# Optimization experiments

Hardware: AMD Instinct MI355X
Metric: run time of the kernel (lower is better)

Reference implementation:

```python
import jax, jax.numpy as jnp
from jax import lax
import numpy as np

D_MODEL = 1024
BATCH = 2
SEQ = 8192
DEPTH = 2
DEC_BATCH = 128
DEC_SEQ = 4
PAST_LEN = 8192
PAGE_SIZE = 128

N_EVEN = (DEPTH + 1) // 2
N_ODD = DEPTH // 2
N_MOD = 9
EPS = 1e-6
NEG = -1e30
GLA_HEADS = 4
GLA_DK = D_MODEL // 16
GLA_DV = D_MODEL // 8
GLA_GATE_RANK = 16
GLA_TAU = 16.0
GLA_CHUNK = 64
POOL_WINDOWS = (2, 4, 8, 16)
POOL_GROUP = D_MODEL // 8
POOL_WIDTH = len(POOL_WINDOWS) * POOL_GROUP
POOL_HIST = max(POOL_WINDOWS) - 1
MLA_HEADS = 8
MLA_Q_RANK = 3 * D_MODEL // 8
MLA_KV_RANK = D_MODEL // 4
MLA_NOPE = D_MODEL // 16
MLA_ROPE = D_MODEL // 32
MLA_V = D_MODEL // 16
MLA_SCALE = (MLA_NOPE + MLA_ROPE) ** -0.5
ROPE_BASE = 10000.0
Q_BLOCK = 128
CONV_WIDTH = 31
CONV_CH = D_MODEL // 2
CONV_HIST = CONV_WIDTH - 1
D_FF = 2816
EV_IN_SIZES = (GLA_HEADS * GLA_DK, GLA_HEADS * GLA_DK, GLA_HEADS * GLA_DV, GLA_HEADS * GLA_DV, GLA_GATE_RANK, POOL_WIDTH)
EV_IN = sum(EV_IN_SIZES)
EV_OUT = GLA_HEADS * GLA_DV + POOL_WIDTH
OD_IN_SIZES = (MLA_Q_RANK, MLA_KV_RANK, MLA_ROPE, 2 * CONV_CH)
OD_IN = sum(OD_IN_SIZES)
OD_OUT = MLA_HEADS * MLA_V + CONV_CH


def split_cols(z, sizes):
    idx = np.cumsum(sizes)[:-1].tolist()
    return jnp.split(z, idx, axis=-1)


def rmsnorm(x, g):
    xf = x.astype(jnp.float32)
    y = xf * lax.rsqrt(jnp.mean(xf * xf, axis=-1, keepdims=True) + EPS)
    return (y * g.astype(jnp.float32)).astype(x.dtype)


def layernorm(x, g, b):
    xf = x.astype(jnp.float32)
    mu = jnp.mean(xf, axis=-1, keepdims=True)
    var = jnp.mean(jnp.square(xf - mu), axis=-1, keepdims=True)
    y = (xf - mu) * lax.rsqrt(var + EPS)
    return (y * g.astype(jnp.float32) + b.astype(jnp.float32)).astype(x.dtype)


def rope(x, pos):
    half = x.shape[-1] // 2
    freqs = ROPE_BASE ** (-jnp.arange(half, dtype=jnp.float32) / half)
    ang = pos.astype(jnp.float32)[:, None] * freqs[None, :]
    shape = (pos.shape[0],) + (1,) * (x.ndim - 3) + (half,)
    cos = jnp.cos(ang).reshape(shape)
    sin = jnp.sin(ang).reshape(shape)
    xf = x.astype(jnp.float32)
    x1, x2 = xf[..., :half], xf[..., half:]
    return jnp.concatenate([x1 * cos - x2 * sin, x2 * cos + x1 * sin], axis=-1).astype(x.dtype)


def modulate(x, g, shift, scale):
    return rmsnorm(x, g) * (1.0 + scale[:, None, :]) + shift[:, None, :]


def swiglu(h, w1, w3, w2):
    return (jax.nn.silu(h @ w1) * (h @ w3)) @ w2


def gla_recurrence(q, k, v, log_a, s0):
    B, T, H, _ = q.shape
    DV = v.shape[-1]
    C = GLA_CHUNK if T % GLA_CHUNK == 0 else T
    n = T // C

    def chunks(t):
        return t.astype(jnp.float32).reshape(B, n, C, H, t.shape[-1]).transpose(1, 0, 3, 2, 4)

    causal = jnp.tril(jnp.ones((C, C), dtype=bool))

    def step(S, inp):
        qc, kc, vc, ac = inp
        b = jnp.cumsum(ac, axis=2)
        b_last = b[:, :, -1:, :]
        qi = qc * jnp.exp(b)
        ki = kc * jnp.exp(-b)
        att = jnp.where(causal, jnp.einsum('bhtk,bhsk->bhts', qi, ki), 0.0)
        o = jnp.einsum('bhtk,bhkv->bhtv', qi, S) + jnp.einsum('bhts,bhsv->bhtv', att, vc)
        S = jnp.exp(b_last)[:, :, 0, :, None] * S + jnp.einsum('bhsk,bhsv->bhkv', kc * jnp.exp(b_last - b), vc)
        return S, o

    S, o = lax.scan(step, s0.astype(jnp.float32), (chunks(q), chunks(k), chunks(v), chunks(log_a)))
    o = o.transpose(1, 0, 3, 2, 4).reshape(B, T, H, DV)
    return o.astype(v.dtype), S.astype(s0.dtype)


def pool_mix(u, hist, p0, pool_w, pool_scale):
    B, T, _ = u.shape
    L = POOL_HIST
    full = jnp.concatenate([hist, u], axis=1)
    cs = jnp.cumsum(full.astype(jnp.float32), axis=1)
    cs = jnp.concatenate([jnp.zeros((B, 1, POOL_WIDTH), jnp.float32), cs], axis=1)
    t = jnp.arange(T)
    means = []
    for g, w in enumerate(POOL_WINDOWS):
        sl = slice(g * POOL_GROUP, (g + 1) * POOL_GROUP)
        win = cs[:, L + 1:, sl] - cs[:, L + 1 - w:L + 1 - w + T, sl]
        cnt = jnp.minimum(p0 + t + 1, w).astype(jnp.float32)
        means.append(win / cnt[None, :, None])
    pooled = jnp.concatenate(means, axis=-1).astype(u.dtype) - u
    mixed = jnp.einsum('btgc,gcd->btgd', pooled.reshape(B, T, len(POOL_WINDOWS), POOL_GROUP), pool_w)
    return mixed.reshape(B, T, POOL_WIDTH) * pool_scale, full[:, -L:]


def even_mixer(h, s0, hist, p0, w_in, gate_w2, gate_b, out_norm, pool_w, pool_scale, w_out):
    B, T, _ = h.shape
    q, k, v, r, g_low, u = split_cols(h @ w_in, EV_IN_SIZES)
    log_a = jax.nn.log_sigmoid((g_low @ gate_w2 + gate_b).astype(jnp.float32)) / GLA_TAU
    hd = lambda t, d: t.reshape(B, T, GLA_HEADS, d)
    o, S = gla_recurrence(hd(q, GLA_DK) * (GLA_DK ** -0.5), hd(k, GLA_DK), hd(v, GLA_DV), hd(log_a, GLA_DK), s0)
    o = rmsnorm(o, out_norm.reshape(GLA_HEADS, GLA_DV)).reshape(B, T, GLA_HEADS * GLA_DV) * jax.nn.silu(r)
    pooled, hist_new = pool_mix(u, hist, p0, pool_w, pool_scale)
    y = jnp.concatenate([o, pooled], axis=-1) @ w_out
    return y, S, hist_new


def mla_scores(q_lat, q_rope, ckv, kr):
    s = jnp.einsum('bqhr,bkr->bhqk', q_lat, ckv, preferred_element_type=jnp.float32)
    s = s + jnp.einsum('bqhd,bkd->bhqk', q_rope, kr, preferred_element_type=jnp.float32)
    return s * MLA_SCALE


def mla_prompt(q_lat, q_rope, ckv, kr):
    B, T, H, R = q_lat.shape
    blk = Q_BLOCK if T % Q_BLOCK == 0 else T
    nb = T // blk
    kpos = jnp.arange(T)

    def one(args):
        ql, qr, qpos = args
        s = mla_scores(ql, qr, ckv, kr)
        s = jnp.where(kpos[None, :] <= qpos[:, None], s, NEG)
        p = jax.nn.softmax(s, axis=-1).astype(ckv.dtype)
        return jnp.einsum('bhqk,bkr->bqhr', p, ckv)

    to_blocks = lambda t: t.reshape((B, nb, blk) + t.shape[2:]).swapaxes(0, 1)
    out = lax.map(one, (to_blocks(q_lat), to_blocks(q_rope), kpos.reshape(nb, blk)))
    return out.swapaxes(0, 1).reshape(B, T, H, R)


def mla_sample(q_lat, q_rope, ckv, kr, past_ckv, past_kr):
    T = q_lat.shape[1]
    P = past_ckv.shape[1]
    s_past = mla_scores(q_lat, q_rope, past_ckv, past_kr)
    s_new = mla_scores(q_lat, q_rope, ckv, kr)
    s_new = jnp.where(jnp.tril(jnp.ones((T, T), dtype=bool)), s_new, NEG)
    p = jax.nn.softmax(jnp.concatenate([s_past, s_new], axis=-1), axis=-1).astype(ckv.dtype)
    return (jnp.einsum('bhqk,bkr->bqhr', p[..., :P], past_ckv)
            + jnp.einsum('bhqk,bkr->bqhr', p[..., P:], ckv))


def odd_mixer(h, conv_hist, p0, past, w_in, q_norm, w_uq, kv_norm, w_uk, w_uv,
              conv_w, conv_b, conv_norm_g, conv_norm_b, w_out):
    B, T, _ = h.shape
    cq, ckv_raw, kr_raw, glu = split_cols(h @ w_in, OD_IN_SIZES)
    pos = p0 + jnp.arange(T)
    q = (rmsnorm(cq, q_norm) @ w_uq).reshape(B, T, MLA_HEADS, MLA_NOPE + MLA_ROPE)
    q_nope, q_rope = q[..., :MLA_NOPE], rope(q[..., MLA_NOPE:], pos)
    q_lat = jnp.einsum('bthd,rhd->bthr', q_nope, w_uk)
    ckv = rmsnorm(ckv_raw, kv_norm)
    kr = rope(kr_raw, pos)
    if past is None:
        lat = mla_prompt(q_lat, q_rope, ckv, kr)
    else:
        lat = mla_sample(q_lat, q_rope, ckv, kr, past[0], past[1])
    attn = jnp.einsum('bthr,rhv->bthv', lat, w_uv).reshape(B, T, MLA_HEADS * MLA_V)
    a, gt = jnp.split(glu, 2, axis=-1)
    u = a * jax.nn.sigmoid(gt)
    full = jnp.concatenate([conv_hist, u], axis=1)
    cv = lax.conv_general_dilated(full, conv_w[:, None, :], window_strides=(1,), padding='VALID',
                                  dimension_numbers=('NWC', 'WIO', 'NWC'), feature_group_count=CONV_CH)
    cv = jax.nn.silu(layernorm(cv + conv_b, conv_norm_g, conv_norm_b))
    y = jnp.concatenate([attn, cv], axis=-1) @ w_out
    return y, ckv, kr, full[:, -CONV_HIST:]


def forward(x, c, p0, gla_init, pool_init, conv_init, mla_past, p):
    B = x.shape[0]
    new_gla, new_pool, new_ckv, new_kr, new_conv = [], [], [], [], []
    for layer in range(DEPTH):
        mod = (jax.nn.silu(c) @ p['ada_w'][layer] + p['ada_b'][layer]).reshape(B, N_MOD, D_MODEL)
        h = modulate(x, p['norm_g'][layer, 0], mod[:, 0], mod[:, 1])
        x = x + 0.5 * mod[:, 2][:, None, :] * swiglu(h, p['ffn_w1'][layer, 0], p['ffn_w3'][layer, 0], p['ffn_w2'][layer, 0])
        h = modulate(x, p['norm_g'][layer, 1], mod[:, 3], mod[:, 4])
        i = layer // 2
        if layer % 2 == 0:
            y, S, hist = even_mixer(h, gla_init[i], pool_init[i], p0, p['ev_w_in'][i], p['ev_gate_w2'][i], p['ev_gate_b'][i],
                                    p['ev_out_norm'][i], p['ev_pool_w'][i], p['ev_pool_scale'][i], p['ev_w_out'][i])
            new_gla.append(S)
            new_pool.append(hist)
        else:
            past = None if mla_past is None else mla_past[i]
            y, ckv, kr, chist = odd_mixer(h, conv_init[i], p0, past, p['od_w_in'][i], p['od_q_norm'][i], p['od_w_uq'][i],
                                          p['od_kv_norm'][i], p['od_w_uk'][i], p['od_w_uv'][i], p['od_conv_w'][i],
                                          p['od_conv_b'][i], p['od_conv_norm_g'][i], p['od_conv_norm_b'][i], p['od_w_out'][i])
            new_ckv.append(ckv)
            new_kr.append(kr)
            new_conv.append(chist)
        x = x + mod[:, 5][:, None, :] * y
        h = modulate(x, p['norm_g'][layer, 2], mod[:, 6], mod[:, 7])
        x = x + 0.5 * mod[:, 8][:, None, :] * swiglu(h, p['ffn_w1'][layer, 1], p['ffn_w3'][layer, 1], p['ffn_w2'][layer, 1])
    y = rmsnorm(x, p['final_norm'])
    return (y, jnp.stack(new_gla), jnp.stack(new_pool), jnp.stack(new_ckv), jnp.stack(new_kr), jnp.stack(new_conv))
# ... rest of the reference not shown
```

## Files before the change

### kernel.hip

```cpp
#include <hip/hip_runtime.h>
#include <cstdio>
#include <cstdint>
#define GAS __attribute__((address_space(1)))
#define LAS __attribute__((address_space(3)))
constexpr int DM = 1024, MP = 16384, MS = 512, MT = MP + MS, TP = 8192, NBAT = 130, FF = 2816;
constexpr int MODLD = 18432;
constexpr int ZE = 2304, ZO = 1792;
constexpr float QSCALE = 0.10206207261596577f * 1.4426950408889634f;
__device__ __forceinline__ int bidx(int row) { return row < MP ? (row >> 13) : 2 + ((row - MP) >> 2); }
__device__ __forceinline__ int posof(int row) { return row < MP ? (row & (TP - 1)) : TP + ((row - MP) & 3); }
__device__ __forceinline__ float bf2f(unsigned short b) { return __uint_as_float(((unsigned)b) << 16); }
__device__ __forceinline__ unsigned f2bf(float f) { unsigned u = __builtin_bit_cast(unsigned, f); return (u + 0x7fffu + ((u >> 16) & 1u)) >> 16; }
__device__ __forceinline__ unsigned pk2(float lo, float hi) { return f2bf(lo) | (f2bf(hi) << 16); }
__device__ __forceinline__ float sigmoidf_(float x) { return 1.0f / (1.0f + __expf(-x)); }
__device__ __forceinline__ float siluf_(float x) { return x / (1.0f + __expf(-x)); }
namespace pg8 {
#define PG8_LAS __attribute__((address_space(3)))
typedef unsigned short bf16_t;
typedef short bf16x8 __attribute__((ext_vector_type(8)));
typedef float f32x4 __attribute__((ext_vector_type(4)));
typedef unsigned u32x4 __attribute__((ext_vector_type(4)));
constexpr int BM = 256, BK = 64, HALF = 128, HTB = HALF * BK * 2  , STAGE_BYTES = 8 * HTB, NXCD = 8, WGM = 8;

__host__ __device__ __forceinline__ int lds_byte(int r, int c) { const int st = (r >> 4) * 2 + (c >> 5), rr = r & 15, cc = c & 31, ob = rr * 64 + cc * 2; return st * 1024 + (ob ^ (((ob >> 9) & 1) << 5)); }
__host__ __device__ __forceinline__ void stage_rc(int b, int& R, int& C) { const int st = b / 1024, sb = b % 1024, swz = sb ^ (((sb >> 9) & 1) << 5); R = (st >> 1) * 16 + swz / 64; C = (st & 1) * 32 + (swz % 64) / 2; }
__host__ __device__ __forceinline__ int perm32(int rho) { const int n = rho >> 4, i = rho & 15; return 8 * (i >> 2) + 4 * n + (i & 3); }

struct Unit { int pm, pn, koff; };
struct Gemm { const bf16_t* A; const bf16_t* Bt; int M, N, K, lda, ldb; };

struct StaticOrder {
    int nM, nN, nwg, G, c;
    __host__ __device__ void init(int M, int N, int G_, int c_) { nM = M / BM; nN = N / BM; nwg = nM * nN; G = G_; c = c_; }
    __host__ __device__ bool next(int i, Unit& u) const {
        const long L = (long)i * G + c; if (L >= nwg) return false;
        int wgid = (int)L; { const int q = nwg / NXCD, r = nwg % NXCD, xcd = wgid % NXCD, off = wgid / NXCD; wgid = (xcd < r ? xcd * (q + 1) : r * (q + 1) + (xcd - r) * q) + off; }
        const int nig = WGM * nN, gid = wgid / nig, fm = gid * WGM, gsz = (nM - fm) < WGM ? (nM - fm) : WGM;
        u.pm = fm + ((wgid % nig) % gsz); u.pn = (wgid % nig) / gsz; u.koff = 0; return true;
    }
    __device__ __forceinline__ void a_ready(const Unit&) const {}
    __device__ __forceinline__ void done(const Unit&) const {}
};
struct SplitKOrder {
    int pm0, nP, nN, nch, kc, G, c;
    __device__ bool next(int i, Unit& u) const { const int j = i * G + c; if (j >= nP * nN * nch) return false; const int ch = j % nch, t = j / nch; u.pn = t % nN; u.pm = pm0 + t / nN; u.koff = ch * kc; return true; }
    __device__ __forceinline__ void a_ready(const Unit&) const {}
    __device__ __forceinline__ void done(const Unit&) const {}
};

__device__ __forceinline__ unsigned cvt_pk_bf16(float lo, float hi) { unsigned r; asm volatile("v_cvt_pk_bf16_f32 %0, %1, %2" : "=v"(r) : "v"(lo), "v"(hi)); return r; }

struct EpiPlain {
    static constexpr bool PERM = true, AFTER_DRAIN = false;
    bf16_t* O; int ldc;
    __device__ __forceinline__ void operator()(const f32x4 (&acc)[2][2][4][2], const Unit& u, int wr, int wc, int fr, int fq) const {
        const int row0 = u.pm * BM + wr * 64 + fr, col0 = u.pn * BM + wc * 32 + 8 * fq;
#pragma unroll
        for (int ai = 0; ai < 2; ++ai)
#pragma unroll
            for (int m = 0; m < 4; ++m) { bf16_t* rowp = O + (size_t)(row0 + ai * HALF + m * 16) * ldc + col0;
#pragma unroll
                for (int bj = 0; bj < 2; ++bj) { const f32x4 v0 = acc[ai][bj][m][0], v1 = acc[ai][bj][m][1];
                    u32x4 w; w.x = cvt_pk_bf16(v0[0], v0[1]); w.y = cvt_pk_bf16(v0[2], v0[3]); w.z = cvt_pk_bf16(v1[0], v1[1]); w.w = cvt_pk_bf16(v1[2], v1[3]);
                    *(u32x4*)(rowp + bj * HALF) = w; } }
    }
};
struct EpiSwiglu {
    static constexpr bool PERM = true, AFTER_DRAIN = false;
    bf16_t* O; int ldc;
    __device__ __forceinline__ void operator()(const f32x4 (&acc)[2][2][4][2], const Unit& u, int wr, int wc, int fr, int fq) const {
        const int row0 = u.pm * BM + wr * 64 + fr, col0 = u.pn * HALF + wc * 32 + 8 * fq;
#pragma unroll
        for (int ai = 0; ai < 2; ++ai)
#pragma unroll
            for (int m = 0; m < 4; ++m) { bf16_t* rowp = O + (size_t)(row0 + ai * HALF + m * 16) * ldc + col0;
                float o[8];
#pragma unroll
                for (int n = 0; n < 2; ++n)
#pragma unroll
                    for (int e = 0; e < 4; ++e) { const float g = acc[ai][0][m][n][e], uu = acc[ai][1][m][n][e]; o[n * 4 + e] = siluf_(g) * uu; }
                u32x4 w; w.x = cvt_pk_bf16(o[0], o[1]); w.y = cvt_pk_bf16(o[2], o[3]); w.z = cvt_pk_bf16(o[4], o[5]); w.w = cvt_pk_bf16(o[6], o[7]);
                *(u32x4*)rowp = w; }
    }
};
struct EpiRes {
    static constexpr bool PERM = false, AFTER_DRAIN = false;
    const float* bp; const float* bs; float* out; const float* gate; float coef;
    __device__ __forceinline__ void operator()(const f32x4 (&acc)[2][2][4][2], const Unit& u, int wr, int wc, int fr, int fq) const {
#pragma unroll
        for (int ai = 0; ai < 2; ++ai)
#pragma unroll
            for (int m = 0; m < 4; ++m) { const int row = u.pm * BM + ai * HALF + wr * 64 + m * 16 + fr; const int b = bidx(row);
                const float* base = (row < MP ? bp : bs) + (size_t)row * DM; const float* gr = gate + (size_t)b * MODLD; float* orow = out + (size_t)row * DM;
#pragma unroll
                for (int bj = 0; bj < 2; ++bj)
#pragma unroll
                    for (int n = 0; n < 2; ++n) { const int col = u.pn * BM + bj * HALF + wc * 32 + n * 16 + 4 * fq;
                        const f32x4 xin = *(const f32x4*)(base + col), g = *(const f32x4*)(gr + col);
// ... 303 lines not shown
enum { RM_ID = 0, RM_W1 = 1, RM_W3 = 2, RM_EVIN = 3 };
__device__ __forceinline__ int map_row(int mode, int n) {
    if (mode == RM_W1) return 256 * (n >> 7) + (n & 127);
    if (mode == RM_W3) return 256 * (n >> 7) + 128 + (n & 127);
    if (mode == RM_EVIN) return n < 1536 ? n : (n < 1552 ? 2048 + (n - 1536) : 1536 + (n - 1552));
    return n;
}
__device__ __forceinline__ void p0_transpose_item(const float* W, int N, bf16* WT, int ldk, int mode, LAS float* scr, int item, int lane) {
    const int nblk = (N + 31) / 32, kb = item / nblk, nb = item % nblk, k0 = 64 * kb, n0 = 32 * nb;
    const bool okc = (n0 + (lane & 31)) < N;
    float tv[32];
#pragma unroll
    for (int i = 0; i < 32; ++i) { const int kk = 2 * i + (lane >> 5); tv[i] = okc ? __builtin_nontemporal_load(W + (size_t)(k0 + kk) * N + n0 + (lane & 31)) : 0.f; }
#pragma unroll
    for (int i = 0; i < 32; ++i) { const int kk = 2 * i + (lane >> 5); scr[kk * 33 + (lane & 31)] = tv[i]; }
    LDS_WAIT(); asm volatile("" ::: "memory");
    const int c = lane & 7;
#pragma unroll
    for (int j = 0; j < 4; ++j) { const int n = (lane >> 3) + 8 * j; const LAS float* s = scr + (8 * c) * 33 + n;
        v4u o; o.x = pk2(s[0 * 33], s[1 * 33]); o.y = pk2(s[2 * 33], s[3 * 33]); o.z = pk2(s[4 * 33], s[5 * 33]); o.w = pk2(s[6 * 33], s[7 * 33]);
        if (n0 + n < N) *(GAS v4u*)(WT + (size_t)map_row(mode, n0 + n) * ldk + k0 + 8 * c) = o; }
    LDS_WAIT(); asm volatile("" ::: "memory");
}
__device__ __forceinline__ void p0_prologue(Frame& F, const Args& A) {
    LAS float* scr = (LAS float*)(F.lds + F.wave * 16384);
    const int gw = F.bx * NWAVES + F.wave, NGW = F.G * NWAVES;
    const float* ffn_w1 = (const float*)A.in[13]; const float* ffn_w3 = (const float*)A.in[14]; const float* ffn_w2 = (const float*)A.in[15];
    const float* ev_w_in = (const float*)A.in[16]; const float* ev_w_out = (const float*)A.in[22]; const float* od_w_in = (const float*)A.in[23]; const float* od_w_out = (const float*)A.in[33];
    const float* w_uq = (const float*)A.in[25]; const float* w_uk = (const float*)A.in[27]; const float* w_uv = (const float*)A.in[28]; const float* ada_w = (const float*)A.in[10];
    constexpr int I_W1 = 16 * 88, I_W2 = 44 * 32, I_FFN = 2 * I_W1 + I_W2;
    constexpr int I_EVIN = 16 * 65, I_EVOUT = 8 * 32, I_ODIN = 16 * 53, I_ODOUT = 16 * 32, I_UQ = 6 * 24, I_UK = 4 * 16, I_ADA = 16 * 288;
    constexpr int NITEMS = 4 * I_FFN + I_EVIN + I_EVOUT + I_ODIN + I_ODOUT + I_UQ + 2 * I_UK + 2 * I_ADA;
    for (int it = gw; it < NITEMS; it += NGW) {
        int r = it;
        if (r < 4 * I_FFN) { const int i = r / I_FFN; r -= i * I_FFN;
            bf16* w13 = WS_PTR(bf16, WS_W13T + (size_t)i * W13T_STRIDE); bf16* w2 = WS_PTR(bf16, WS_W2T + (size_t)i * W2T_STRIDE);
            if (r < I_W1) { p0_transpose_item(ffn_w1 + (size_t)i * DM * FF, FF, w13, DM, RM_W1, scr, r, F.lane); continue; } r -= I_W1;
            if (r < I_W1) { p0_transpose_item(ffn_w3 + (size_t)i * DM * FF, FF, w13, DM, RM_W3, scr, r, F.lane); continue; } r -= I_W1;
            p0_transpose_item(ffn_w2 + (size_t)i * FF * DM, DM, w2, FF, RM_ID, scr, r, F.lane); continue; }
        r -= 4 * I_FFN;
        if (r < I_EVIN) { p0_transpose_item(ev_w_in, 2064, WS_PTR(bf16, WS_EVIN), DM, RM_EVIN, scr, r, F.lane); continue; } r -= I_EVIN;
        if (r < I_EVOUT) { p0_transpose_item(ev_w_out, DM, WS_PTR(bf16, WS_EVOUT), DM, RM_ID, scr, r, F.lane); continue; } r -= I_EVOUT;
        if (r < I_ODIN) { p0_transpose_item(od_w_in, 1696, WS_PTR(bf16, WS_ODIN), DM, RM_ID, scr, r, F.lane); continue; } r -= I_ODIN;
        if (r < I_ODOUT) { p0_transpose_item(od_w_out, DM, WS_PTR(bf16, WS_ODOUT), DM, RM_ID, scr, r, F.lane); continue; } r -= I_ODOUT;
        if (r < I_UQ) { p0_transpose_item(w_uq, 768, WS_PTR(bf16, WS_WUQ), 384, RM_ID, scr, r, F.lane); continue; } r -= I_UQ;
        if (r < I_UK) { p0_transpose_item(w_uk, 512, WS_PTR(bf16, WS_WKV), 256, RM_ID, scr, r, F.lane); continue; } r -= I_UK;
        if (r < I_UK) { p0_transpose_item(w_uv, 512, WS_PTR(bf16, WS_WKV) + 512 * 256, 256, RM_ID, scr, r, F.lane); continue; } r -= I_UK;
        { const int l = r / I_ADA; r -= l * I_ADA; p0_transpose_item(ada_w + (size_t)l * DM * 9216, 9216, WS_PTR(bf16, WS_ADAT) + (size_t)l * 9216 * DM, DM, RM_ID, scr, r, F.lane); }
    }
    { constexpr int NZ = (240 + 96) * (DM / 8);
      for (int i = F.bx * 512 + F.tid; i < NZ; i += F.G * 512) { const int rr = i / (DM / 8), c8 = i % (DM / 8);
          bf16* dst = rr < 240 ? WS_PTR(bf16, WS_EVIN) + (size_t)(2064 + rr) * DM : WS_PTR(bf16, WS_ODIN) + (size_t)(1696 + rr - 240) * DM;
          *(GAS v4u*)(dst + c8 * 8) = (v4u){0u, 0u, 0u, 0u}; } }
    { const float* pool_w = (const float*)A.in[20]; const float* pool_scale = (const float*)A.in[21]; bf16* evo = WS_PTR(bf16, WS_EVOUT);
      for (int it = gw; it < 512; it += NGW) { const int g = it >> 7, c = it & 127;
          f32x4 acc[4] = {{0.f, 0.f, 0.f, 0.f}, {0.f, 0.f, 0.f, 0.f}, {0.f, 0.f, 0.f, 0.f}, {0.f, 0.f, 0.f, 0.f}};
          for (int d = 0; d < 128; ++d) { const float a = pool_w[(size_t)(g * 128 + c) * 128 + d] * pool_scale[g * 128 + d];
              const float* wr = ev_w_out + (size_t)(512 + g * 128 + d) * DM + 4 * F.lane;
#pragma unroll
              for (int j = 0; j < 4; ++j) acc[j] += a * *(const f32x4*)(wr + 256 * j); }
#pragma unroll
          for (int j = 0; j < 4; ++j)
#pragma unroll
              for (int e = 0; e < 4; ++e) evo[(size_t)(256 * j + 4 * F.lane + e) * DM + 512 + g * 128 + c] = (bf16)f2bf(acc[j][e]); } }
    { const float* cp = (const float*)A.in[8]; const float* cs = (const float*)A.in[9]; bf16* sc = WS_PTR(bf16, WS_SC);
      for (int r = gw; r < 256; r += NGW) { const float* src = r < 2 ? cp + (size_t)r * DM : cs + (size_t)(r - 2) * DM;
#pragma unroll
          for (int j = 0; j < 4; ++j) { f32x4 v = {0.f, 0.f, 0.f, 0.f}; if (r < NBAT) v = *(const f32x4*)(src + 4 * F.lane + 256 * j);
              v2u o; o.x = r < NBAT ? pk2(siluf_(v[0]), siluf_(v[1])) : 0u; o.y = r < NBAT ? pk2(siluf_(v[2]), siluf_(v[3])) : 0u;
              *(GAS v2u*)(sc + (size_t)r * DM + 4 * F.lane + 256 * j) = o; } } }
    { const f32x4* xs = (const f32x4*)A.in[1]; f32x4* xd = (f32x4*)(WS_PTR(float, WS_X) + (size_t)MP * DM);
      for (int i = F.bx * 512 + F.tid; i < MS * DM / 4; i += F.G * 512) xd[i] = xs[i]; }
    { float* rt = WS_PTR(float, WS_RT);
      for (int i = F.bx * 512 + F.tid; i < 8196 * 16; i += F.G * 512) { const int pos = i >> 4, k = i & 15;
          const float freq = exp2f(-(float)k * 0.8304820237218406f);    const float ang = (float)pos * freq; float s, c; sincosf(ang, &s, &c);
          *(f32x2*)(rt + 2 * (size_t)i) = (f32x2){c, s}; } }
}

__device__ __forceinline__ void nm_phase(Frame& F, const float* bp, const float* bs, const float* g, const float* modsh, bf16* H, float* X, const float* slab, int nch, const float* pgate, float pcoef) {
    const int gw = F.bx * NWAVES + F.wave, NGW = F.G * NWAVES;
    f32x4 gv[4];
#pragma unroll
    for (int j = 0; j < 4; ++j) gv[j] = *(const f32x4*)(g + 4 * F.lane + 256 * j);
    for (int row = gw; row < MT; row += NGW) {
        const float* xr = (row < MP ? bp : bs) + (size_t)row * DM + 4 * F.lane;
        f32x4 v[4]; float ss = 0.f;
#pragma unroll
        for (int j = 0; j < 4; ++j) v[j] = *(const f32x4*)(xr + 256 * j);
        if (row >= MP && nch > 0) { f32x4 a[4] = {{0.f, 0.f, 0.f, 0.f}, {0.f, 0.f, 0.f, 0.f}, {0.f, 0.f, 0.f, 0.f}, {0.f, 0.f, 0.f, 0.f}};
            for (int k = 0; k < nch; ++k) { const float* sp = slab + ((size_t)k * MS + (row - MP)) * DM + 4 * F.lane;
#pragma unroll
                for (int j = 0; j < 4; ++j) a[j] += *(const f32x4*)(sp + 256 * j); }
            const float* gp = pgate + (size_t)bidx(row) * MODLD + 4 * F.lane;
#pragma unroll
            for (int j = 0; j < 4; ++j) { v[j] += (*(const f32x4*)(gp + 256 * j) * pcoef) * a[j]; *(f32x4*)(X + (size_t)row * DM + 4 * F.lane + 256 * j) = v[j]; } }
#pragma unroll
        for (int j = 0; j < 4; ++j) ss += (v[j][0] * v[j][0] + v[j][1] * v[j][1]) + (v[j][2] * v[j][2] + v[j][3] * v[j][3]);
        const float rstd = 1.0f / sqrtf(wave_sum(ss) * (1.0f / DM) + 1e-6f);
        const float* mrow = modsh + (size_t)bidx(row) * MODLD + 4 * F.lane;
#pragma unroll
        for (int j = 0; j < 4; ++j) { const f32x4 sh = *(const f32x4*)(mrow + 256 * j), sc = *(const f32x4*)(mrow + DM + 256 * j);
            const f32x4 h = (v[j] * rstd) * gv[j] * (sc + 1.0f) + sh;
            v2u o; o.x = pk2(h[0], h[1]); o.y = pk2(h[2], h[3]);
            *(GAS v2u*)(H + (size_t)row * DM + 4 * F.lane + 256 * j) = o; }
    }
}
__device__ __forceinline__ void final_phase(Frame& F, const float* X, const float* g, float* out, const float* slab, int nch, const float* pgate, float pcoef) {
    const int gw = F.bx * NWAVES + F.wave, NGW = F.G * NWAVES;
    f32x4 gv[4];
#pragma unroll
    for (int j = 0; j < 4; ++j) gv[j] = *(const f32x4*)(g + 4 * F.lane + 256 * j);
    for (int row = gw; row < MT; row += NGW) {
        const float* xr = X + (size_t)row * DM + 4 * F.lane;
        f32x4 v[4]; float ss = 0.f;
#pragma unroll
        for (int j = 0; j < 4; ++j) v[j] = *(const f32x4*)(xr + 256 * j);
        if (row >= MP) { f32x4 a[4] = {{0.f, 0.f, 0.f, 0.f}, {0.f, 0.f, 0.f, 0.f}, {0.f, 0.f, 0.f, 0.f}, {0.f, 0.f, 0.f, 0.f}};
            for (int k = 0; k < nch; ++k) { const float* sp = slab + ((size_t)k * MS + (row - MP)) * DM + 4 * F.lane;
#pragma unroll
                for (int j = 0; j < 4; ++j) a[j] += *(const f32x4*)(sp + 256 * j); }
            const float* gp = pgate + (size_t)bidx(row) * MODLD + 4 * F.lane;
#pragma unroll
            for (int j = 0; j < 4; ++j) v[j] += (*(const f32x4*)(gp + 256 * j) * pcoef) * a[j]; }
#pragma unroll
        for (int j = 0; j < 4; ++j) ss += (v[j][0] * v[j][0] + v[j][1] * v[j][1]) + (v[j][2] * v[j][2] + v[j][3] * v[j][3]);
        const float rstd = 1.0f / sqrtf(wave_sum(ss) * (1.0f / DM) + 1e-6f);
#pragma unroll
        for (int j = 0; j < 4; ++j) *(f32x4*)(out + (size_t)row * DM + 4 * F.lane + 256 * j) = (v[j] * rstd) * gv[j];
    }
}
__device__ __forceinline__ float logsig16(float x) { return (fminf(x, 0.f) - __logf(1.0f + __expf(-fabsf(x)))) * (1.0f / 16.0f); }
__device__ __forceinline__ void gla_cumdecay(Frame& F, const bf16* Z, int row0, int h, const float* gate_w2, const float* gate_b, LAS float* bcs, LAS float* gl, LAS float* seg) {
    const int tid = F.tid;
    { const int t = tid >> 3, j2 = (tid & 7) * 2; const unsigned w = *(const unsigned*)(Z + (size_t)(row0 + t) * ZE + 2048 + j2);
      gl[t * 16 + j2] = bf2f((unsigned short)(w & 0xffffu)); gl[t * 16 + j2 + 1] = bf2f((unsigned short)(w >> 16)); }
    __syncthreads();
    { const int t = tid >> 3, dk8 = (tid & 7) * 8; float x[8];
      { const f32x4 b0 = *(const f32x4*)(gate_b + h * 64 + dk8), b1 = *(const f32x4*)(gate_b + h * 64 + dk8 + 4);
#pragma unroll
        for (int e = 0; e < 4; ++e) { x[e] = b0[e]; x[4 + e] = b1[e]; } }
#pragma unroll
      for (int j = 0; j < 16; ++j) { const float gv = gl[t * 16 + j]; const f32x4 w0 = *(const f32x4*)(gate_w2 + j * 256 + h * 64 + dk8), w1 = *(const f32x4*)(gate_w2 + j * 256 + h * 64 + dk8 + 4);
#pragma unroll
          for (int e = 0; e < 4; ++e) { x[e] += gv * w0[e]; x[4 + e] += gv * w1[e]; } }
#pragma unroll
      for (int e = 0; e < 8; ++e) bcs[t * 64 + dk8 + e] = logsig16(x[e]); }
    __syncthreads();
    { const int dk = tid & 63, sg = tid >> 6; float run = 0.f;
#pragma unroll
      for (int i = 0; i < 8; ++i) { run += bcs[(sg * 8 + i) * 64 + dk]; bcs[(sg * 8 + i) * 64 + dk] = run; }
      seg[sg * 64 + dk] = run; }
    __syncthreads();
    { const int dk = tid & 63, sg = tid >> 6; float pre = 0.f;
      for (int s = 0; s < sg; ++s) pre += seg[s * 64 + dk];
#pragma unroll
      for (int i = 0; i < 8; ++i) bcs[(sg * 8 + i) * 64 + dk] += pre; }
    __syncthreads();
}
__device__ __forceinline__ void gla_g1_unit(Frame& F, const Args& A, int unit) {
    const bf16* Z = WS_PTR(bf16, WS_Z); float* US = WS_PTR(float, WS_US); float* DS = WS_PTR(float, WS_DS);
    int tid = threadIdx.x; asm volatile("" : "+v"(tid)); F.tid = tid; F.lane = tid & 63; F.wave = __builtin_amdgcn_readfirstlane(tid >> 6);
    const int bh = unit >> 7, n = unit & 127, b = bh >> 2, h = bh & 3, row0 = b * TP + n * 64;
    LAS float* bcs = (LAS float*)F.lds; LAS float* kk = bcs + 4096; LAS float* vv = kk + 4096; LAS float* gl = vv + 8192; LAS float* seg = gl + 1024;
    gla_cumdecay(F, Z, row0, h, (const float*)A.in[17], (const float*)A.in[18], bcs, gl, seg);
    { const int s = tid >> 3, dk8 = (tid & 7) * 8; const v4u kw = *(const v4u*)(Z + (size_t)(row0 + s) * ZE + 256 + h * 64 + dk8);
#pragma unroll
      for (int e = 0; e < 4; ++e) { const unsigned w = kw[e]; const int d0 = dk8 + 2 * e;
          kk[s * 64 + d0] = bf2f((unsigned short)(w & 0xffffu)) * __expf(bcs[63 * 64 + d0] - bcs[s * 64 + d0]);
          kk[s * 64 + d0 + 1] = bf2f((unsigned short)(w >> 16)) * __expf(bcs[63 * 64 + d0 + 1] - bcs[s * 64 + d0 + 1]); }
      const int dv16 = (tid & 7) * 16;
#pragma unroll
      for (int q = 0; q < 2; ++q) { const v4u vw = *(const v4u*)(Z + (size_t)(row0 + s) * ZE + 512 + h * 128 + dv16 + 8 * q);
// ... 109 lines not shown
      const float tot = red[2 * t] + red[2 * t + 1]; const float rstd = 1.0f / sqrtf(tot * (1.0f / 128.0f) + 1e-6f);
      const float gn = ((const float*)A.in[19])[h * 128 + dv]; const float rr = bf2f(Z[(size_t)(row0 + t) * ZE + 1024 + h * 128 + dv]);
      OP[(size_t)(row0 + t) * DM + h * 128 + dv] = (bf16)f2bf(o * rstd * gn * siluf_(rr)); }
#pragma unroll
    for (int j = 0; j < 4; ++j) { const int e = 4 * (tid + 512 * j), dk = e >> 7, dv = e & 127; const float dec = __expf(bc[3 * 64 + dk]);
        f32x4 sn = *(const LAS f32x4*)(S0 + e) * dec;
#pragma unroll
        for (int s = 0; s < 4; ++s) sn += kk[s * 64 + dk] * *(const LAS f32x4*)(vv + s * 128 + dv);
        *(f32x4*)(Sout + e) = sn; }
    __syncthreads();
}
__device__ __forceinline__ void pool_prompt_unit(Frame& F, int unit) {
    const bf16* Z = WS_PTR(bf16, WS_Z); bf16* OP = WS_PTR(bf16, WS_OP); float* hp = F.out + O_POOLP;
    int c = threadIdx.x; asm volatile("" : "+v"(c));
    const int b = unit >> 7, t0 = (unit & 127) * 64, w = 2 << (c >> 7); const size_t rb = (size_t)b * TP;
    float s = 0.f;
    { float pv[16];
#pragma unroll
      for (int j = 0; j < 16; ++j) { const int t = t0 - 1 - j; pv[j] = (j < w && t >= 0) ? bf2f(Z[(rb + t) * ZE + 1536 + c]) : 0.f; }
#pragma unroll
      for (int j = 0; j < 16; ++j) s += pv[j]; }
#pragma unroll 1
    for (int tb = t0; tb < t0 + 64; tb += 16) { float uv[16], ov[16];
#pragma unroll
        for (int j = 0; j < 16; ++j) { const int t = tb + j; uv[j] = bf2f(Z[(rb + t) * ZE + 1536 + c]); ov[j] = (t - w >= 0) ? bf2f(Z[(rb + t - w) * ZE + 1536 + c]) : 0.f; }
#pragma unroll
        for (int j = 0; j < 16; ++j) { const int t = tb + j; s += uv[j]; s -= ov[j];
            const float cnt = (float)((t + 1 < w) ? t + 1 : w);
            OP[(rb + t) * DM + 512 + c] = (bf16)f2bf(s / cnt - uv[j]);
            if (t >= TP - 15) hp[((size_t)b * 15 + (t - (TP - 15))) * 512 + c] = uv[j]; } }
}
__device__ __forceinline__ void pool_sample_unit(Frame& F, const Args& A, int b) {
    const bf16* Z = WS_PTR(bf16, WS_Z); bf16* OP = WS_PTR(bf16, WS_OP); float* hs = F.out + O_POOLS + (size_t)b * 15 * 512; const float* hin = (const float*)A.in[3] + (size_t)b * 15 * 512;
    int c = threadIdx.x; asm volatile("" : "+v"(c));
    const int w = 2 << (c >> 7); float full[19];
#pragma unroll
    for (int i = 0; i < 15; ++i) full[i] = hin[i * 512 + c];
#pragma unroll
    for (int t = 0; t < 4; ++t) full[15 + t] = bf2f(Z[(size_t)(MP + 4 * b + t) * ZE + 1536 + c]);
#pragma unroll
    for (int t = 0; t < 4; ++t) { float s = 0.f;
#pragma unroll
        for (int j = 0; j < 16; ++j) if (j < w) s += full[15 + t - j];
        OP[(size_t)(MP + 4 * b + t) * DM + 512 + c] = (bf16)f2bf(s / (float)w - full[15 + t]); }
#pragma unroll
    for (int i = 0; i < 15; ++i) hs[i * 512 + c] = full[4 + i];
}
__device__ __forceinline__ void even_mid_phase(Frame& F, const Args& A) {
    constexpr int N1 = 1024, N2 = 512, N3 = 256, N4 = 128;
    for (int u = F.bx; u < N1 + N2 + N3 + N4; u += F.G) {
        if (u < N1) gla_g1_unit(F, A, u);
        else if (u < N1 + N2) gla_sample_unit(F, A, u - N1);
        else if (u < N1 + N2 + N3) pool_prompt_unit(F, u - N1 - N2);
        else pool_sample_unit(F, A, u - N1 - N2 - N3);
    }
}
__device__ __forceinline__ void odd_rows(Frame& F, const Args& A) {
    const bf16* Z = WS_PTR(bf16, WS_Z); bf16* CQN = WS_PTR(bf16, WS_CQN); bf16* CKVB = WS_PTR(bf16, WS_CKVB); bf16* KRB = WS_PTR(bf16, WS_KRB); const float* rt = WS_PTR(float, WS_RT);
    const float* q_norm = (const float*)A.in[24]; const float* kv_norm = (const float*)A.in[26];
    const int gw = F.bx * NWAVES + F.wave, NGW = F.G * NWAVES, lane = F.lane;
    for (int row = gw; row < MT; row += NGW) {
        const bf16* zr = Z + (size_t)row * ZO;
        { float v[6]; float ss = 0.f;
#pragma unroll
          for (int j = 0; j < 3; ++j) { const unsigned w = *(const unsigned*)(zr + 2 * lane + 128 * j); v[2 * j] = bf2f((unsigned short)(w & 0xffffu)); v[2 * j + 1] = bf2f((unsigned short)(w >> 16)); ss += v[2 * j] * v[2 * j] + v[2 * j + 1] * v[2 * j + 1]; }
          const float rstd = 1.0f / sqrtf(wave_sum(ss) * (1.0f / 384.0f) + 1e-6f);
#pragma unroll
          for (int j = 0; j < 3; ++j) { const int c = 2 * lane + 128 * j; *(GAS unsigned*)(CQN + (size_t)row * 384 + c) = pk2(v[2 * j] * rstd * q_norm[c], v[2 * j + 1] * rstd * q_norm[c + 1]); } }
        { const v2u w = *(const v2u*)(zr + 384 + 4 * lane); f32x4 v = {bf2f((unsigned short)(w.x & 0xffffu)), bf2f((unsigned short)(w.x >> 16)), bf2f((unsigned short)(w.y & 0xffffu)), bf2f((unsigned short)(w.y >> 16))};
          const float ss = wave_sum((v[0] * v[0] + v[1] * v[1]) + (v[2] * v[2] + v[3] * v[3])); const float rstd = 1.0f / sqrtf(ss * (1.0f / 256.0f) + 1e-6f);
          const f32x4 o = (v * rstd) * *(const f32x4*)(kv_norm + 4 * lane);
          *(f32x4*)(F.out + O_CKV + (size_t)row * 256 + 4 * lane) = o;
          v2u ob; ob.x = pk2(o[0], o[1]); ob.y = pk2(o[2], o[3]); *(GAS v2u*)(CKVB + (size_t)row * 256 + 4 * lane) = ob; }
        if (lane < 16) { const float x1 = bf2f(zr[640 + lane]), x2 = bf2f(zr[640 + 16 + lane]); const f32x2 cs = *(const f32x2*)(rt + (size_t)posof(row) * 32 + 2 * lane);
          const float o1 = x1 * cs[0] - x2 * cs[1], o2 = x2 * cs[0] + x1 * cs[1];
          F.out[O_KR + (size_t)row * 32 + lane] = o1; F.out[O_KR + (size_t)row * 32 + 16 + lane] = o2;
          KRB[(size_t)row * 32 + lane] = (bf16)f2bf(o1); KRB[(size_t)row * 32 + 16 + lane] = (bf16)f2bf(o2); }
    }
}
template <bool SAMPLE> __device__ __forceinline__ void conv_unit(Frame& F, const Args& A, int unit) {
    constexpr int NTOK = SAMPLE ? 4 : 32, NR = NTOK + 30;
    const bf16* Z = WS_PTR(bf16, WS_Z); bf16* OP = WS_PTR(bf16, WS_OP);
    const float* conv_w = (const float*)A.in[29]; const float* conv_b = (const float*)A.in[30]; const float* ng = (const float*)A.in[31]; const float* nb = (const float*)A.in[32];
    const int c = F.tid; LAS float* ut = (LAS float*)F.lds;
    LAS float* stat = ut + 62 * 512;
    const int b = SAMPLE ? unit : (unit >> 8), t0 = SAMPLE ? 0 : (unit & 255) * 32; const size_t rb = SAMPLE ? (size_t)(MP + 4 * b) : (size_t)b * TP;
    constexpr int FB = SAMPLE ? 17 : 16;
#pragma unroll 1
    for (int r0 = 0; r0 < NR; r0 += FB) { bf16 av[FB], gv[FB]; float hv[FB];
#pragma unroll
        for (int q = 0; q < FB; ++q) { const int rr = r0 + q, t = t0 - 30 + rr; av[q] = 0; gv[q] = 0; hv[q] = 0.f;
            if (rr < NR) { if (t >= 0) { const bf16* zr = Z + (rb + t) * ZO; av[q] = zr[672 + c]; gv[q] = zr[1184 + c]; }
                           else if (SAMPLE) hv[q] = ((const float*)A.in[6])[((size_t)b * 30 + rr) * 512 + c]; } }
#pragma unroll
        for (int q = 0; q < FB; ++q) { const int rr = r0 + q, t = t0 - 30 + rr;
            if (rr < NR) ut[rr * 512 + c] = (t >= 0) ? bf2f(av[q]) * sigmoidf_(bf2f(gv[q])) : hv[q]; } }
    float w[31];
#pragma unroll
    for (int j = 0; j < 31; ++j) w[j] = conv_w[j * 512 + c];
    const float bias = conv_b[c];
    if (SAMPLE) { float* cs = F.out + O_CONVS + (size_t)b * 30 * 512;
        for (int i = 0; i < 30; ++i) cs[i * 512 + c] = ut[(4 + i) * 512 + c]; }
    else if (t0 == TP - 32) { float* cp = F.out + O_CONVP + (size_t)b * 30 * 512;
        for (int i = 0; i < 30; ++i) cp[i * 512 + c] = ut[(32 + i) * 512 + c]; }
#pragma unroll 4
    for (int tt = 0; tt < NTOK; ++tt) { float a = bias;
#pragma unroll
        for (int j = 0; j < 31; ++j) a += w[j] * ut[(tt + j) * 512 + c];
        ut[tt * 512 + c] = a; }
    __syncthreads();
    for (int tt = F.wave; tt < NTOK; tt += NWAVES) { float s1 = 0.f, s2 = 0.f;
#pragma unroll
        for (int j = 0; j < 8; ++j) { const float x = ut[tt * 512 + F.lane + 64 * j]; s1 += x; s2 += x * x; }
        s1 = wave_sum(s1); s2 = wave_sum(s2); const float mean = s1 * (1.0f / 512.0f); const float var = fmaxf(s2 * (1.0f / 512.0f) - mean * mean, 0.f);
        if (F.lane == 0) { stat[2 * tt] = mean; stat[2 * tt + 1] = 1.0f / sqrtf(var + 1e-6f); } }
    __syncthreads();
    const float gg = ng[c], bb = nb[c];
#pragma unroll 4
    for (int tt = 0; tt < NTOK; ++tt) { const float y = (ut[tt * 512 + c] - stat[2 * tt]) * stat[2 * tt + 1] * gg + bb;
        OP[(rb + t0 + tt) * DM + 512 + c] = (bf16)f2bf(siluf_(y)); }
    __syncthreads();
}
__device__ __forceinline__ void odd_thin_phase(Frame& F, const Args& A) {
    odd_rows(F, A);
    for (int u = F.bx; u < 512 + 128; u += F.G) { if (u < 512) conv_unit<false>(F, A, u); else conv_unit<true>(F, A, u - 512); }
}
typedef short v4i16_t __attribute__((ext_vector_type(4)));
__device__ __forceinline__ s16x4 vtr(const LAS unsigned char* p) { return __builtin_bit_cast(s16x4, __builtin_amdgcn_ds_read_tr16_b64_v4i16((LAS v4i16_t*)p)); }
#define LBAR() asm volatile("s_waitcnt lgkmcnt(0)\n\ts_barrier" ::: "memory")
__device__ __forceinline__ float xhalf_max(float v) { auto rr = __builtin_amdgcn_permlane32_swap(__float_as_uint(v), __float_as_uint(v), false, false); return fmaxf(__uint_as_float(rr[0]), __uint_as_float(rr[1])); }
__device__ __forceinline__ float xhalf_sum(float v) { auto rr = __builtin_amdgcn_permlane32_swap(__float_as_uint(v), __float_as_uint(v), false, false); return __uint_as_float(rr[0]) + __uint_as_float(rr[1]); }
__device__ __forceinline__ int crow(int r, int hi) { return (r & 3) + 8 * (r >> 2) + 4 * hi; }
__device__ __forceinline__ bf16x8 pack8(const f32x16& p, int s8) {
    v4u w; w.x = pg8::cvt_pk_bf16(p[s8 + 0], p[s8 + 1]); w.y = pg8::cvt_pk_bf16(p[s8 + 2], p[s8 + 3]); w.z = pg8::cvt_pk_bf16(p[s8 + 4], p[s8 + 5]); w.w = pg8::cvt_pk_bf16(p[s8 + 6], p[s8 + 7]);
    return __builtin_bit_cast(bf16x8, w);
}
constexpr int PA_KROW = 208, PA_VROW = 144, PA_VOFF = 64 * PA_KROW, PA_BUF = PA_VOFF + 64 * PA_VROW;
__device__ __forceinline__ void pattn_unit(Frame& F, int b, int h, int qb) {
    const bf16* Q = WS_PTR(bf16, WS_Q); const bf16* KV = WS_PTR(bf16, WS_KV); const bf16* KRB = WS_PTR(bf16, WS_KRB); bf16* OP = WS_PTR(bf16, WS_OP);
    int tid = threadIdx.x; asm volatile("" : "+v"(tid));
    const int lane = tid & 63, wid = __builtin_amdgcn_readfirstlane(tid >> 6), r32 = lane & 31, hi = lane >> 5;
    const size_t rb = (size_t)b * TP; const int q0w = 256 * qb + 32 * wid, NT = 4 * (qb + 1);
    LAS unsigned char* L = F.lds;
    const int skey = tid >> 3, sc = tid & 7, rkey = tid >> 2, rc = tid & 3;
    const bf16* gk = KV + (rb + skey) * 1024 + h * 64 + 8 * sc; const bf16* gv = gk + 512; const bf16* gr = KRB + (rb + rkey) * 32 + 8 * rc;
    const int lk = skey * PA_KROW + (sc << 4), lv = PA_VOFF + skey * PA_VROW + (sc << 4), lr = rkey * PA_KROW + ((8 + rc) << 4);
    v4u sk, sv, sr = {0u, 0u, 0u, 0u};
#define PA_LOAD(kt) do { sk = *(const v4u*)(gk + (size_t)(kt) * 64 * 1024); sv = *(const v4u*)(gv + (size_t)(kt) * 64 * 1024); if (tid < 256) sr = *(const v4u*)(gr + (size_t)(kt) * 64 * 32); } while (0)
#define PA_STORE(bufo) do { *(LAS v4u*)(L + (bufo) + lk) = sk; *(LAS v4u*)(L + (bufo) + lv) = sv; if (tid < 256) *(LAS v4u*)(L + (bufo) + lr) = sr; } while (0)
    PA_LOAD(0);
    bf16x8 qf[6];
    { const bf16* qp = Q + (rb + q0w + r32) * 768 + h * 96 + 8 * hi;
#pragma unroll
      for (int kk = 0; kk < 6; ++kk) qf[kk] = *(const bf16x8*)(qp + 16 * kk); }
    f32x16 o0 = {}, o1 = {}; float mrun = -1e30f, lrun = 0.f;
    PA_STORE(0);
    LBAR();
    const int aoffk = r32 * PA_KROW + (hi << 4);
    const int g = lane >> 4, i16 = lane & 15, hg = g >> 1;
    const int voff = PA_VOFF + (4 * hg + (i16 >> 2)) * PA_VROW + ((16 * (g & 1) + 4 * (i16 & 3)) << 1);
    for (int kt = 0; kt < NT; ++kt) {
        const int bufo = (kt & 1) * PA_BUF;
        if (kt + 1 < NT) PA_LOAD(kt + 1);
        if (64 * kt <= q0w + 31) {
            f32x16 p0 = {}, p1 = {};
            { bf16x8 ka[12];
#pragma unroll
              for (int kk = 0; kk < 6; ++kk) { ka[2 * kk] = *(const LAS bf16x8*)(L + bufo + aoffk + 32 * kk); ka[2 * kk + 1] = *(const LAS bf16x8*)(L + bufo + aoffk + 32 * PA_KROW + 32 * kk); }
#pragma unroll
              for (int kk = 0; kk < 6; ++kk) { p0 = __builtin_amdgcn_mfma_f32_32x32x16_bf16(ka[2 * kk], qf[kk], p0, 0, 0, 0); p1 = __builtin_amdgcn_mfma_f32_32x32x16_bf16(ka[2 * kk + 1], qf[kk], p1, 0, 0, 0); } }
            s16x4 vlo[8], vhi[8];
#pragma unroll
            for (int hf = 0; hf < 2; ++hf)
#pragma unroll
                for (int s = 0; s < 2; ++s)
#pragma unroll
                    for (int dt = 0; dt < 2; ++dt) { const int a0 = bufo + voff + (32 * hf + 16 * s) * PA_VROW + 64 * dt; vlo[(hf * 2 + s) * 2 + dt] = vtr(L + a0); vhi[(hf * 2 + s) * 2 + dt] = vtr(L + a0 + 8 * PA_VROW); }
            if (64 * kt + 63 > q0w) { const int qq = q0w + r32;
#pragma unroll
                for (int r = 0; r < 16; ++r) { const int key = 64 * kt + crow(r, hi); if (key > qq) p0[r] = -INFINITY; if (key + 32 > qq) p1[r] = -INFINITY; } }
            float mt = fmaxf(p0[0], p1[0]);
#pragma unroll
            for (int r = 1; r < 16; ++r) mt = fmaxf(mt, fmaxf(p0[r], p1[r]));
            mt = xhalf_max(mt);
            const float mnew = fmaxf(mrun, mt), alpha = __builtin_amdgcn_exp2f(mrun - mnew); mrun = mnew;
            float rs = 0.f;
#pragma unroll
            for (int r = 0; r < 16; ++r) { p0[r] = __builtin_amdgcn_exp2f(p0[r] - mnew); p1[r] = __builtin_amdgcn_exp2f(p1[r] - mnew); rs += p0[r] + p1[r]; }
            rs = xhalf_sum(rs); lrun = lrun * alpha + rs;
#pragma unroll
            for (int r = 0; r < 16; ++r) { o0[r] *= alpha; o1[r] *= alpha; }
#pragma unroll
            for (int hf = 0; hf < 2; ++hf)
#pragma unroll
                for (int s = 0; s < 2; ++s) { const bf16x8 pb = pack8(hf ? p1 : p0, 8 * s);
#pragma unroll
                    for (int dt = 0; dt < 2; ++dt) { const s16x4 lo = vlo[(hf * 2 + s) * 2 + dt], hh = vhi[(hf * 2 + s) * 2 + dt];
                        const bf16x8 va = {lo[0], lo[1], lo[2], lo[3], hh[0], hh[1], hh[2], hh[3]};
                        if (dt == 0) o0 = __builtin_amdgcn_mfma_f32_32x32x16_bf16(va, pb, o0, 0, 0, 0); else o1 = __builtin_amdgcn_mfma_f32_32x32x16_bf16(va, pb, o1, 0, 0, 0); } }
        }
        if (kt + 1 < NT) PA_STORE(((kt + 1) & 1) * PA_BUF);
        LBAR();
// ... 301 lines not shown
```

Measured before the change: 2.803 ms.

## Register-resident conv window, two-row RMSNorm batching, fast reciprocal in sigmoid/silu

The Conformer depthwise-conv unit now keeps the 62- or 34-row input window and the per-token accumulators in registers instead of staging them in LDS. It reorders the loops so each weight is loaded once and applied to every token, and writes only the conv outputs to LDS for the LayerNorm statistics. The prompt-row adaLN RMSNorm loop handles two rows per wave per iteration to raise memory-level parallelism, and sample rows get their own loop. sigmoid and silu now use the hardware reciprocal instead of a full division, which costs some precision and raises register pressure in the conv unit.

```diff
diff --git a/kernel.hip b/kernel.hip
--- a/kernel.hip
+++ b/kernel.hip
@@ -12,8 +12,8 @@
 __device__ __forceinline__ float bf2f(unsigned short b) { return __uint_as_float(((unsigned)b) << 16); }
 __device__ __forceinline__ unsigned f2bf(float f) { unsigned u = __builtin_bit_cast(unsigned, f); return (u + 0x7fffu + ((u >> 16) & 1u)) >> 16; }
 __device__ __forceinline__ unsigned pk2(float lo, float hi) { return f2bf(lo) | (f2bf(hi) << 16); }
-__device__ __forceinline__ float sigmoidf_(float x) { return 1.0f / (1.0f + __expf(-x)); }
-__device__ __forceinline__ float siluf_(float x) { return x / (1.0f + __expf(-x)); }
+__device__ __forceinline__ float sigmoidf_(float x) { return __builtin_amdgcn_rcpf(1.0f + __expf(-x)); }
+__device__ __forceinline__ float siluf_(float x) { return x * __builtin_amdgcn_rcpf(1.0f + __expf(-x)); }
 namespace pg8 {
 #define PG8_LAS __attribute__((address_space(3)))
 typedef unsigned short bf16_t;
@@ -483,12 +483,34 @@
     f32x4 gv[4];
 #pragma unroll
     for (int j = 0; j < 4; ++j) gv[j] = *(const f32x4*)(g + 4 * F.lane + 256 * j);
-    for (int row = gw; row < MT; row += NGW) {
-        const float* xr = (row < MP ? bp : bs) + (size_t)row * DM + 4 * F.lane;
+    for (int row = gw; row < MP; row += 2 * NGW) {
+        const int row2 = row + NGW; const bool has2 = row2 < MP; const int r2 = has2 ? row2 : row;
+        const float* xa = bp + (size_t)row * DM + 4 * F.lane; const float* xb = bp + (size_t)r2 * DM + 4 * F.lane;
+        const float* ma = modsh + (size_t)(row >> 13) * MODLD + 4 * F.lane; const float* mb = modsh + (size_t)(r2 >> 13) * MODLD + 4 * F.lane;
+        f32x4 va[4], vb[4], sha[4], sca[4], shb[4], scb[4]; float sa = 0.f, sb = 0.f;
+#pragma unroll
+        for (int j = 0; j < 4; ++j) { va[j] = *(const f32x4*)(xa + 256 * j); vb[j] = *(const f32x4*)(xb + 256 * j); }
+#pragma unroll
+        for (int j = 0; j < 4; ++j) { sha[j] = *(const f32x4*)(ma + 256 * j); sca[j] = *(const f32x4*)(ma + DM + 256 * j); shb[j] = *(const f32x4*)(mb + 256 * j); scb[j] = *(const f32x4*)(mb + DM + 256 * j); }
+#pragma unroll
+        for (int j = 0; j < 4; ++j) { sa += (va[j][0] * va[j][0] + va[j][1] * va[j][1]) + (va[j][2] * va[j][2] + va[j][3] * va[j][3]); sb += (vb[j][0] * vb[j][0] + vb[j][1] * vb[j][1]) + (vb[j][2] * vb[j][2] + vb[j][3] * vb[j][3]); }
+#pragma unroll
+        for (int o = 1; o < 64; o <<= 1) { sa += __shfl_xor(sa, o); sb += __shfl_xor(sb, o); }
+        const float ra = 1.0f / sqrtf(sa * (1.0f / DM) + 1e-6f), rb2 = 1.0f / sqrtf(sb * (1.0f / DM) + 1e-6f);
+#pragma unroll
+        for (int j = 0; j < 4; ++j) { const f32x4 h = (va[j] * ra) * gv[j] * (sca[j] + 1.0f) + sha[j]; v2u o; o.x = pk2(h[0], h[1]); o.y = pk2(h[2], h[3]);
+            *(GAS v2u*)(H + (size_t)row * DM + 4 * F.lane + 256 * j) = o; }
+        if (has2) {
+#pragma unroll
+            for (int j = 0; j < 4; ++j) { const f32x4 h = (vb[j] * rb2) * gv[j] * (scb[j] + 1.0f) + shb[j]; v2u o; o.x = pk2(h[0], h[1]); o.y = pk2(h[2], h[3]);
+                *(GAS v2u*)(H + (size_t)row2 * DM + 4 * F.lane + 256 * j) = o; } }
+    }
+    for (int row = MP + gw; row < MT; row += NGW) {
+        const float* xr = bs + (size_t)row * DM + 4 * F.lane;
         f32x4 v[4]; float ss = 0.f;
 #pragma unroll
         for (int j = 0; j < 4; ++j) v[j] = *(const f32x4*)(xr + 256 * j);
-        if (row >= MP && nch > 0) { f32x4 a[4] = {{0.f, 0.f, 0.f, 0.f}, {0.f, 0.f, 0.f, 0.f}, {0.f, 0.f, 0.f, 0.f}, {0.f, 0.f, 0.f, 0.f}};
+        if (nch > 0) { f32x4 a[4] = {{0.f, 0.f, 0.f, 0.f}, {0.f, 0.f, 0.f, 0.f}, {0.f, 0.f, 0.f, 0.f}, {0.f, 0.f, 0.f, 0.f}};
             for (int k = 0; k < nch; ++k) { const float* sp = slab + ((size_t)k * MS + (row - MP)) * DM + 4 * F.lane;
 #pragma unroll
                 for (int j = 0; j < 4; ++j) a[j] += *(const f32x4*)(sp + 256 * j); }
@@ -764,42 +786,44 @@
     constexpr int NTOK = SAMPLE ? 4 : 32, NR = NTOK + 30;
     const bf16* Z = WS_PTR(bf16, WS_Z); bf16* OP = WS_PTR(bf16, WS_OP);
     const float* conv_w = (const float*)A.in[29]; const float* conv_b = (const float*)A.in[30]; const float* ng = (const float*)A.in[31]; const float* nb = (const float*)A.in[32];
-    const int c = F.tid; LAS float* ut = (LAS float*)F.lds;
-    LAS float* stat = ut + 62 * 512;
+    int c = threadIdx.x; asm volatile("" : "+v"(c)); const int lane = c & 63, wave = __builtin_amdgcn_readfirstlane(c >> 6);
+    LAS float* cvl = (LAS float*)F.lds;
+    LAS float* stat = cvl + 32 * 512;
     const int b = SAMPLE ? unit : (unit >> 8), t0 = SAMPLE ? 0 : (unit & 255) * 32; const size_t rb = SAMPLE ? (size_t)(MP + 4 * b) : (size_t)b * TP;
-    constexpr int FB = SAMPLE ? 17 : 16;
-#pragma unroll 1
-    for (int r0 = 0; r0 < NR; r0 += FB) { bf16 av[FB], gv[FB]; float hv[FB];
-#pragma unroll
-        for (int q = 0; q < FB; ++q) { const int rr = r0 + q, t = t0 - 30 + rr; av[q] = 0; gv[q] = 0; hv[q] = 0.f;
-            if (rr < NR) { if (t >= 0) { const bf16* zr = Z + (rb + t) * ZO; av[q] = zr[672 + c]; gv[q] = zr[1184 + c]; }
-                           else if (SAMPLE) hv[q] = ((const float*)A.in[6])[((size_t)b * 30 + rr) * 512 + c]; } }
-#pragma unroll
-        for (int q = 0; q < FB; ++q) { const int rr = r0 + q, t = t0 - 30 + rr;
-            if (rr < NR) ut[rr * 512 + c] = (t >= 0) ? bf2f(av[q]) * sigmoidf_(bf2f(gv[q])) : hv[q]; } }
-    float w[31];
-#pragma unroll
-    for (int j = 0; j < 31; ++j) w[j] = conv_w[j * 512 + c];
-    const float bias = conv_b[c];
+    float u[NR];
+    { bf16 av[NR], gv[NR];
+#pragma unroll
+      for (int rr = 0; rr < NR; ++rr) { const int t = t0 - 30 + rr; av[rr] = 0; gv[rr] = 0; u[rr] = 0.f;
+          if (t >= 0) { const bf16* zr = Z + (rb + t) * ZO; av[rr] = zr[672 + c]; gv[rr] = zr[1184 + c]; }
+          else if (SAMPLE) u[rr] = ((const float*)A.in[6])[((size_t)b * 30 + rr) * 512 + c]; }
+#pragma unroll
+      for (int rr = 0; rr < NR; ++rr) { const int t = t0 - 30 + rr; if (t >= 0) u[rr] = bf2f(av[rr]) * sigmoidf_(bf2f(gv[rr])); } }
     if (SAMPLE) { float* cs = F.out + O_CONVS + (size_t)b * 30 * 512;
-        for (int i = 0; i < 30; ++i) cs[i * 512 + c] = ut[(4 + i) * 512 + c]; }
+#pragma unroll
+        for (int i = 0; i < 30; ++i) cs[i * 512 + c] = u[4 + i]; }
     else if (t0 == TP - 32) { float* cp = F.out + O_CONVP + (size_t)b * 30 * 512;
-        for (int i = 0; i < 30; ++i) cp[i * 512 + c] = ut[(32 + i) * 512 + c]; }
-#pragma unroll 4
-    for (int tt = 0; tt < NTOK; ++tt) { float a = bias;
-#pragma unroll
-        for (int j = 0; j < 31; ++j) a += w[j] * ut[(tt + j) * 512 + c];
-        ut[tt * 512 + c] = a; }
-    __syncthreads();
-    for (int tt = F.wave; tt < NTOK; tt += NWAVES) { float s1 = 0.f, s2 = 0.f;
-#pragma unroll
-        for (int j = 0; j < 8; ++j) { const float x = ut[tt * 512 + F.lane + 64 * j]; s1 += x; s2 += x * x; }
+#pragma unroll
+        for (int i = 0; i < 30; ++i) cp[i * 512 + c] = u[32 + i]; }
+    float cv[NTOK];
+    { const float bias = conv_b[c];
+#pragma unroll
+      for (int tt = 0; tt < NTOK; ++tt) cv[tt] = bias;
+#pragma unroll
+      for (int j = 0; j < 31; ++j) { const float w = conv_w[j * 512 + c];
+#pragma unroll
+          for (int tt = 0; tt < NTOK; ++tt) cv[tt] += w * u[tt + j]; } }
+#pragma unroll
+    for (int tt = 0; tt < NTOK; ++tt) cvl[tt * 512 + c] = cv[tt];
+    __syncthreads();
+    for (int tt = wave; tt < NTOK; tt += NWAVES) { float s1 = 0.f, s2 = 0.f;
+#pragma unroll
+        for (int j = 0; j < 8; ++j) { const float x = cvl[tt * 512 + lane + 64 * j]; s1 += x; s2 += x * x; }
         s1 = wave_sum(s1); s2 = wave_sum(s2); const float mean = s1 * (1.0f / 512.0f); const float var = fmaxf(s2 * (1.0f / 512.0f) - mean * mean, 0.f);
-        if (F.lane == 0) { stat[2 * tt] = mean; stat[2 * tt + 1] = 1.0f / sqrtf(var + 1e-6f); } }
+        if (lane == 0) { stat[2 * tt] = mean; stat[2 * tt + 1] = 1.0f / sqrtf(var + 1e-6f); } }
     __syncthreads();
     const float gg = ng[c], bb = nb[c];
-#pragma unroll 4
-    for (int tt = 0; tt < NTOK; ++tt) { const float y = (ut[tt * 512 + c] - stat[2 * tt]) * stat[2 * tt + 1] * gg + bb;
+#pragma unroll
+    for (int tt = 0; tt < NTOK; ++tt) { const float y = (cv[tt] - stat[2 * tt]) * stat[2 * tt + 1] * gg + bb;
         OP[(rb + t0 + tt) * DM + 512 + c] = (bf16)f2bf(siluf_(y)); }
     __syncthreads();
 }
```

After: 2.609 ms. -6.9%, faster.
